# Kernel tuning notes

Hardware: AMD Instinct MI355X
Metric: run time of the kernel (lower is better)

The kernel has to match this reference:

```python
import jax, jax.numpy as jnp
from jax import lax
import numpy as np

D_MODEL = 1024
BATCH = 4
SEQ = 4096
DEPTH = 4
DEC_BATCH = 8
DEC_SEQ = 8192

N_EVEN = (DEPTH + 1) // 2
N_ODD = DEPTH // 2
NORM_EPS = 1e-6
CHUNK = 64
Q_BLOCK = 128

GLA_HEADS = 4
GLA_DK = D_MODEL // 8
GLA_DV = D_MODEL // 4
GLA_LR = 16
GLA_GATE_NORM = 16.0
GLA_K_TOT = GLA_HEADS * GLA_DK
GLA_V_TOT = GLA_HEADS * GLA_DV

POOL_GROUPS = 4
POOL_WINDOWS = (2, 4, 8, 16)
POOL_DG = D_MODEL // 8
POOL_W = POOL_GROUPS * POOL_DG

MLA_HEADS = 8
MLA_NOPE = D_MODEL // 16
MLA_ROPE = D_MODEL // 32
MLA_DV = D_MODEL // 16
MLA_Q_LORA = 3 * D_MODEL // 8
MLA_KV_LORA = D_MODEL // 4
MLA_W = MLA_HEADS * MLA_DV
ROPE_THETA = 10000.0

ML_HEADS = 4
ML_DH = D_MODEL // 8
ML_W = ML_HEADS * ML_DH

E_SPLITS = (GLA_K_TOT, GLA_K_TOT, GLA_V_TOT, GLA_V_TOT, 2 * GLA_LR, POOL_W, POOL_W)
E_COLS = sum(E_SPLITS)
E_OUT = GLA_V_TOT + POOL_W
O_SPLITS = (MLA_Q_LORA, MLA_KV_LORA, MLA_ROPE, MLA_W, ML_W, ML_W, ML_W, ML_W, 4 * ML_HEADS, ML_W)
O_COLS = sum(O_SPLITS)
O_OUT = MLA_W + ML_W


F32 = jnp.float32


def rmsnorm(x, g):
    xf = x.astype(F32)
    y = xf * lax.rsqrt(jnp.mean(xf * xf, axis=-1, keepdims=True) + NORM_EPS) * g.astype(F32)
    return y.astype(x.dtype)


def head_rmsnorm(o, g):
    y = o * lax.rsqrt(jnp.mean(o * o, axis=-1, keepdims=True) + NORM_EPS) * g.astype(F32)
    B, H, S, d = y.shape
    return y.transpose(0, 2, 1, 3).reshape(B, S, H * d)


def split_cols(z, sizes):
    idx = [int(i) for i in np.cumsum(sizes)[:-1]]
    return jnp.split(z, idx, axis=-1)


def to_heads(t, n_heads):
    B, S, _ = t.shape
    return t.reshape(B, S, n_heads, -1).transpose(0, 2, 1, 3)


def flip_seq(t):
    return jnp.flip(t, axis=2)


def chunk_first(t):
    B, H, S = t.shape[:3]
    t = t.reshape(B, H, S // CHUNK, CHUNK, *t.shape[3:])
    return jnp.moveaxis(t, 2, 0)


def chunk_last(t):
    t = jnp.moveaxis(t, 0, 2)
    B, H, N, L = t.shape[:4]
    return t.reshape(B, H, N * L, *t.shape[4:])


def gla_scan(q, k, v, log_a, inclusive):
    B, H, S, dk = q.shape
    dv = v.shape[-1]
    mask = jnp.tril(jnp.ones((CHUNK, CHUNK), bool), 0 if inclusive else -1)

    def step(state, inp):
        qc, kc, vc, ac = inp
        b = jnp.cumsum(ac, axis=-2)
        b_last = b[..., -1:, :]
        qe = qc * jnp.exp(b)
        a = jnp.einsum('bhid,bhjd->bhij', qe, kc * jnp.exp(-b))
        a = jnp.where(mask, a, 0.0)
        o = jnp.einsum('bhij,bhjv->bhiv', a, vc) + jnp.einsum('bhid,bhdv->bhiv', qe, state)
        state = (jnp.exp(b_last)[..., 0, :, None] * state
                 + jnp.einsum('bhjd,bhjv->bhdv', kc * jnp.exp(b_last - b), vc))
        return state, o

    init = jnp.zeros((B, H, dk, dv), F32)
    _, o = lax.scan(step, init, (chunk_first(q), chunk_first(k), chunk_first(v), chunk_first(log_a)))
    return chunk_last(o)


def mlstm_scan(q, k, v, log_i, log_f, inclusive):
    B, H, S, dk = q.shape
    dv = v.shape[-1]
    mask = jnp.tril(jnp.ones((CHUNK, CHUNK), bool), 0 if inclusive else -1)

    def step(carry, inp):
        C, n, m = carry
        qc, kc, vc, li, lf = inp
        b = jnp.cumsum(lf, axis=-1)
        g = b[..., -1]
        d = jnp.where(mask, b[..., :, None] - b[..., None, :] + li[..., None, :], -jnp.inf)
        inter = b + m[..., None]
        m_t = jnp.maximum(inter, jnp.max(d, axis=-1))
        s = jnp.einsum('bhid,bhjd->bhij', qc, kc) * jnp.exp(d - m_t[..., None])
        e = jnp.exp(inter - m_t)
        num = jnp.einsum('bhij,bhjv->bhiv', s, vc) + e[..., None] * jnp.einsum('bhid,bhdv->bhiv', qc, C)
        den = jnp.sum(s, axis=-1) + e * jnp.einsum('bhid,bhd->bhi', qc, n)
        h = num / jnp.maximum(jnp.abs(den), jnp.exp(-m_t))[..., None]
        lw = g[..., None] - b + li
        m_new = jnp.maximum(g + m, jnp.max(lw, axis=-1))
        wk = jnp.exp(lw - m_new[..., None])
        decay = jnp.exp(g + m - m_new)
        C = decay[..., None, None] * C + jnp.einsum('bhj,bhjd,bhjv->bhdv', wk, kc, vc)
        n = decay[..., None] * n + jnp.einsum('bhj,bhjd->bhd', wk, kc)
        return (C, n, m_new), h

    init = (jnp.zeros((B, H, dk, dv), F32), jnp.zeros((B, H, dk), F32), jnp.zeros((B, H), F32))
    _, h = lax.scan(step, init, (chunk_first(q), chunk_first(k), chunk_first(v),
                                 chunk_first(log_i), chunk_first(log_f)))
    return chunk_last(h)


def multiscale_pool(u, pool_w, pool_scale):
    B, S, _ = u.shape
    ug = u.astype(F32).reshape(B, S, POOL_GROUPS, POOL_DG)
    cs = jnp.concatenate([jnp.zeros_like(ug[:, :1]), jnp.cumsum(ug, axis=1)], axis=1)
    pos = jnp.arange(S)
    outs = []
    for gi, w in enumerate(POOL_WINDOWS):
        lo = jnp.clip(pos - w // 2, 0, S)
        hi = jnp.clip(pos + w // 2, 0, S)
        csg = cs[:, :, gi]
        win_sum = jnp.take(csg, hi, axis=1) - jnp.take(csg, lo, axis=1)
        cnt = (hi - lo).astype(F32)[None, :, None]
        outs.append(win_sum / cnt - ug[:, :, gi])
    pooled = jnp.stack(outs, axis=2)
    mixed = jnp.einsum('bsgc,gcd->bsgd', pooled, pool_w.astype(F32)).reshape(B, S, POOL_W)
    return mixed * pool_scale.astype(F32)


def rope_tables(S):
    inv = ROPE_THETA ** (-jnp.arange(0, MLA_ROPE, 2, dtype=F32) / MLA_ROPE)
    ang = jnp.arange(S, dtype=F32)[:, None] * inv[None, :]
    return jnp.cos(ang), jnp.sin(ang)


def apply_rope(x, cos, sin):
    xf = x.astype(F32)
    x1, x2 = jnp.split(xf, 2, axis=-1)
    return jnp.concatenate([x1 * cos - x2 * sin, x2 * cos + x1 * sin], axis=-1).astype(x.dtype)


def mla_attention(q_nope, q_rope, k_nope, k_rope, v):
    B, S, H, _ = q_nope.shape
    scale = (MLA_NOPE + MLA_ROPE) ** -0.5
    nb = S // Q_BLOCK

    def blocks(t):
        return jnp.moveaxis(t.reshape(B, nb, Q_BLOCK, *t.shape[2:]), 1, 0)

    def attend(qs):
        qn, qr = qs
        s = (jnp.einsum('bqhd,bkhd->bhqk', qn, k_nope, preferred_element_type=F32)
             + jnp.einsum('bqhr,bkr->bhqk', qr, k_rope, preferred_element_type=F32)) * scale
        p = jax.nn.softmax(s, axis=-1)
        return jnp.einsum('bhqk,bkhd->bqhd', p.astype(v.dtype), v)

    o = lax.map(attend, (blocks(q_nope), blocks(q_rope)))
    return jnp.moveaxis(o, 0, 1).reshape(B, S, H * MLA_DV)


def even_layer(h, w_in, a_up, a_bias, gla_norm_g, pool_w, pool_scale, w_out):
    B, S, _ = h.shape
    z = h @ w_in
    q, k, v, gla_gate, a_lr, pool_u, pool_gate = split_cols(z, E_SPLITS)
    q = to_heads(q, GLA_HEADS).astype(F32) * GLA_DK ** -0.5
    k = to_heads(k, GLA_HEADS).astype(F32)
    v = to_heads(v, GLA_HEADS).astype(F32)
    lr_f, lr_b = jnp.split(a_lr, 2, axis=-1)
    log_a_f = jax.nn.log_sigmoid((lr_f @ a_up[0] + a_bias[0]).astype(F32)) / GLA_GATE_NORM
    log_a_b = jax.nn.log_sigmoid((lr_b @ a_up[1] + a_bias[1]).astype(F32)) / GLA_GATE_NORM
    log_a_f = to_heads(log_a_f, GLA_HEADS)
    log_a_b = to_heads(log_a_b, GLA_HEADS)
    o = (gla_scan(q, k, v, log_a_f, True)
         + flip_seq(gla_scan(flip_seq(q), flip_seq(k), flip_seq(v), flip_seq(log_a_b), False)))
    gla_out = head_rmsnorm(o, gla_norm_g).astype(h.dtype) * jax.nn.silu(gla_gate)
    pool_out = multiscale_pool(pool_u, pool_w, pool_scale).astype(h.dtype) * jax.nn.silu(pool_gate)
    return jnp.concatenate([gla_out, pool_out], axis=-1) @ w_out


def odd_layer(h, cos, sin, w_in, q_norm_g, q_up, kv_norm_g, kv_up, if_bias, ml_norm_g, w_out):
    B, S, _ = h.shape
    z = h @ w_in
    cq, ckv, k_rope, mla_gate, mq, mk, mv, mo, mif, ml_gate = split_cols(z, O_SPLITS)
    qh = (rmsnorm(cq, q_norm_g) @ q_up).reshape(B, S, MLA_HEADS, MLA_NOPE + MLA_ROPE)
    q_nope, q_rope = qh[..., :MLA_NOPE], qh[..., MLA_NOPE:]
    kvh = (rmsnorm(ckv, kv_norm_g) @ kv_up).reshape(B, S, MLA_HEADS, MLA_NOPE + MLA_DV)
    k_nope, v_mla = kvh[..., :MLA_NOPE], kvh[..., MLA_NOPE:]
    q_rope = apply_rope(q_rope, cos[:, None, :], sin[:, None, :])
    k_rope = apply_rope(k_rope, cos, sin)
    mla_out = mla_attention(q_nope, q_rope, k_nope, k_rope, v_mla) * jax.nn.silu(mla_gate)
    q = to_heads(mq, ML_HEADS).astype(F32)
    k = to_heads(mk, ML_HEADS).astype(F32) * ML_DH ** -0.5
    v = to_heads(mv, ML_HEADS).astype(F32)
    gates = (mif.astype(F32) + if_bias.astype(F32)).reshape(B, S, 4, ML_HEADS).transpose(2, 0, 3, 1)
    li_f, li_b = gates[0], gates[1]
    lf_f, lf_b = jax.nn.log_sigmoid(gates[2]), jax.nn.log_sigmoid(gates[3])
    hm = (mlstm_scan(q, k, v, li_f, lf_f, True)
          + flip_seq(mlstm_scan(flip_seq(q), flip_seq(k), flip_seq(v), flip_seq(li_b), flip_seq(lf_b), False)))
    ml_out = head_rmsnorm(hm, ml_norm_g) * jax.nn.sigmoid(mo.astype(F32))
    ml_out = ml_out.astype(h.dtype) * jax.nn.silu(ml_gate)
    return jnp.concatenate([mla_out.astype(h.dtype), ml_out], axis=-1) @ w_out


def trunk(x, norm_g, final_norm_g, e_w_in, e_gla_a_up, e_gla_a_bias, e_gla_norm_g, e_pool_w,
          e_pool_scale, e_w_out, o_w_in, o_q_norm_g, o_q_up, o_kv_norm_g, o_kv_up, o_if_bias,
          o_mlstm_norm_g, o_w_out):
    S = x.shape[1]
    cos, sin = rope_tables(S)
    for layer in range(DEPTH):
        h = rmsnorm(x, norm_g[layer])
        i = layer // 2
        if layer % 2 == 0:
            y = even_layer(h, e_w_in[i], e_gla_a_up[i], e_gla_a_bias[i], e_gla_norm_g[i],
                           e_pool_w[i], e_pool_scale[i], e_w_out[i])
        else:
            y = odd_layer(h, cos, sin, o_w_in[i], o_q_norm_g[i], o_q_up[i], o_kv_norm_g[i], o_kv_up[i],
                          o_if_bias[i], o_mlstm_norm_g[i], o_w_out[i])
        x = x + y.astype(x.dtype)
    return rmsnorm(x, final_norm_g)


def setup_inputs(seed: int = 0) -> dict:
    key = jax.random.key(seed)
    ks = jax.random.split(key, 24)
# ... rest of the reference not shown
```

## Files before the change

kernel.hip:

```cpp
#include <hip/hip_runtime.h>
#include <hip/hip_cooperative_groups.h>
#include <cstdio>
namespace cg = cooperative_groups;

#ifndef SINGLE_LAUNCH
#define SINGLE_LAUNCH 1
#endif
#ifndef PHMASK
#define PHMASK 0xFFFF
#endif
#define PH_ON(b) ((PHMASK >> (b)) & 1)
#ifndef PROBE_GEMM
#define PROBE_GEMM 0
#endif
#ifndef PROBE_ATTN
#define PROBE_ATTN 0
#endif
#ifndef PROBE_CHAIN
#define PROBE_CHAIN 0
#endif
#ifndef PROBE_A
#define PROBE_A 0
#endif
#ifndef PROBE_B
#define PROBE_B 0
#endif
#ifndef PROBE_MLCHAIN
#define PROBE_MLCHAIN 0
#endif

typedef unsigned short bf16_t;
typedef __attribute__((ext_vector_type(8))) short bf16x8;
typedef __attribute__((ext_vector_type(4))) float f32x4;
typedef __attribute__((ext_vector_type(4))) unsigned short us4;

constexpr int T_TOK = 81920;
constexpr int T_P = 16384;
constexpr int DM = 1024;
constexpr int NE = 4128, NE_PAD = 4352;
constexpr int NO = 4272, NO_PAD = 4352;
constexpr float EPS = 1e-6f;
constexpr int NPHASE = 26;
constexpr int LDS_BYTES = 72 * 1024;

struct Params {
  const float *x_prompt, *x_sample, *norm_g, *final_norm_g, *e_w_in, *e_a_up, *e_a_bias, *e_gla_norm_g,
      *e_pool_w, *e_pool_scale, *e_w_out, *o_w_in, *o_q_norm_g, *o_q_up, *o_kv_norm_g, *o_kv_up, *o_if_bias,
      *o_ml_norm_g, *o_w_out;
  float* out;
  bf16_t *WinE, *WinO, *WoutE, *WoutO, *QupT, *KVupT, *PoolWT, *AupT;
  int* counters;
  unsigned* bar;
  float* SSQ;
  bf16_t *Qb, *Kt, *VtE, *Gb, *LRb, *PUb, *PGb, *TMP, *QEb, *KdTb;
  float* EB;
  bf16_t *CQb, *CKVb, *KRb, *MGb, *MQb, *MKb, *MKt, *MVt, *MOb, *MLGb, *NUMIf, *NUMIb, *Qa, *KNb, *VtA;
  float *MIF, *EBI, *WKg, *DENI, *DEC;
  int ph_lo, ph_hi;
};

typedef __bf16 hbf2 __attribute__((ext_vector_type(2)));
typedef float hf2 __attribute__((ext_vector_type(2)));
__device__ __forceinline__ bf16_t f2bf(float f) {
  __bf16 b = (__bf16)f;
  return __builtin_bit_cast(bf16_t, b);
}
__device__ __forceinline__ unsigned pk2bf(float a, float b) {
  hf2 v = {a, b};
  hbf2 r = __builtin_convertvector(v, hbf2);
  return __builtin_bit_cast(unsigned, r);
}
__device__ __forceinline__ float bf2f(bf16_t b) { return __uint_as_float(((unsigned)b) << 16); }
__device__ __forceinline__ f32x4 mfma16(bf16x8 a, bf16x8 b, f32x4 c) {
  return __builtin_amdgcn_mfma_f32_16x16x32_bf16(a, b, c, 0, 0, 0);
}
__device__ __forceinline__ float logsigmoidf_(float x) { return fminf(x, 0.f) - log1pf(__expf(-fabsf(x))); }
__device__ __forceinline__ float siluf_(float x) { return x / (1.f + __expf(-x)); }
__device__ __forceinline__ float sigmoidf_(float x) { return 1.f / (1.f + __expf(-x)); }
__device__ __forceinline__ int otid() { int t = threadIdx.x; asm volatile("" : "+v"(t)); return t; }
__device__ __forceinline__ float bperm(int srclane, float v) { return __int_as_float(__builtin_amdgcn_ds_bpermute(srclane << 2, __float_as_int(v))); }
__device__ __forceinline__ float sxor(float v, int m, int lane) { return bperm(lane ^ m, v); }
__device__ __forceinline__ bf16x8 zero8() { bf16x8 z = {0, 0, 0, 0, 0, 0, 0, 0}; return z; }
__device__ __forceinline__ f32x4 zero4() { f32x4 z = {0.f, 0.f, 0.f, 0.f}; return z; }

__device__ __forceinline__ int seq_pos(int tok) { return tok < T_P ? (tok & 4095) : ((tok - T_P) & 8191); }
__device__ __forceinline__ const float* xrow(const float* xa, const float* xb, int tok) {
  return tok < T_P ? xa + (long)tok * DM : xb + (long)(tok - T_P) * DM;
}


#define XB_TMO      128
#define XB_XCNT(j)  (256  + 64 * (j))
#define XB_XSUB(j)  (1280 + 64 * (j))
#define XB_XGEN(j)  (2304 + 64 * (j))
#define XB_TOP      3328
#define XB_TOPGEN   3392
#define XCD_BAR_WORDS 3456
#define XB_SPIN_CAP (1u << 22)
#define LAS __attribute__((address_space(3)))
__device__ __forceinline__ unsigned xb_ld(unsigned* p) { return __hip_atomic_load(p, __ATOMIC_RELAXED, __HIP_MEMORY_SCOPE_AGENT); }
__device__ __forceinline__ unsigned xb_add(unsigned* p, unsigned v) { return __hip_atomic_fetch_add(p, v, __ATOMIC_RELAXED, __HIP_MEMORY_SCOPE_AGENT); }
__device__ __forceinline__ unsigned xb_xcc_id() { return (unsigned)__builtin_amdgcn_s_getreg((3 << 11) | 20) & 0xFu; }
#define XB_SPIN(cond, bar) do { unsigned _sp = 0; while (cond) { __builtin_amdgcn_s_sleep(1); \
    if ((++_sp & 255u) == 0u) { if (xb_ld(&(bar)[XB_TMO])) break; if (_sp > XB_SPIN_CAP) { atomicAdd(&(bar)[XB_TMO], 1u); break; } } } } while (0)
struct XcdBarrier { unsigned* bar; unsigned x; volatile LAS unsigned* st; };
__device__ __forceinline__ XcdBarrier xcd_barrier_post(unsigned* bar, volatile LAS unsigned* st) {
  XcdBarrier b; b.bar = bar; b.x = xb_xcc_id(); b.st = st;
  if (threadIdx.x == 0) (void)xb_add(&bar[XB_XCNT(b.x)], 1u);
  return b;
}
__device__ __forceinline__ void xcd_barrier_complete(unsigned* bar, unsigned x, unsigned& nloc, unsigned& nx) {
  const unsigned G = gridDim.x * gridDim.y * gridDim.z;
  unsigned sum, cnt, mine, sp = 0u;
  for (;;) {
    sum = 0u; cnt = 0u; mine = 0u;
#pragma unroll
    for (unsigned j = 0; j < 16; ++j) { const unsigned cc = xb_ld(&bar[XB_XCNT(j)]); sum += cc; cnt += (cc > 0u) ? 1u : 0u; mine = (j == x) ? cc : mine; }
    if (sum == G) break;
    __builtin_amdgcn_s_sleep(1);
    if ((++sp & 255u) == 0u) { if (xb_ld(&bar[XB_TMO])) break; if (sp > XB_SPIN_CAP) { atomicAdd(&bar[XB_TMO], 1u); break; } }
  }
  nloc = mine > 0u ? mine : 1u; nx = cnt > 0u ? cnt : 1u;
}
__device__ __forceinline__ void xcd_barrier(const XcdBarrier& b) {
  asm volatile("s_waitcnt vmcnt(0)" ::: "memory");
  __syncthreads();
  if (threadIdx.x == 0) {
    unsigned* bar = b.bar;
    __builtin_amdgcn_s_waitcnt(0);
    unsigned nloc = b.st[0], nx = b.st[1];
    if (nloc == 0u) { xcd_barrier_complete(bar, b.x, nloc, nx); b.st[0] = nloc; b.st[1] = nx; }
    const unsigned old = xb_add(&bar[XB_XSUB(b.x)], 1u);
    const unsigned gen = old / nloc;
    if (old + 1u == (gen + 1u) * nloc) {
      __builtin_amdgcn_fence(__ATOMIC_RELEASE, "agent");
      asm volatile("s_waitcnt vmcnt(0)" ::: "memory");
      const unsigned og = xb_add(&bar[XB_TOP], 1u);
      const unsigned tg = og / nx;
      if (og + 1u == (tg + 1u) * nx) xb_add(&bar[XB_TOPGEN], 1u);
      else XB_SPIN(xb_ld(&bar[XB_TOPGEN]) == tg, bar);
      __builtin_amdgcn_fence(__ATOMIC_ACQUIRE, "agent");
      xb_add(&bar[XB_XGEN(b.x)], 1u);
      asm volatile("s_waitcnt vmcnt(0)" ::: "memory");
    } else {
      XB_SPIN(xb_ld(&bar[XB_XGEN(b.x)]) == gen, bar);
      __builtin_amdgcn_fence(__ATOMIC_ACQUIRE, "agent");
      asm volatile("s_waitcnt vmcnt(0)" ::: "memory");
    }
  }
  __syncthreads();
}

__device__ __forceinline__ int colmap(int mode, int n) {
  if (mode == 1) {
    if (n < 512) return 2208 + n;
    if (n < 1024) return 1696 + (n - 512);
    if (n < 1408) return n - 1024;
    if (n < 1664) return 384 + (n - 1408);
    if (n < 2176) return 672 + (n - 1664);
    if (n < 2688) return 1184 + (n - 2176);
    if (n < 3200) return 1696 + (n - 2688);
    if (n < 3712) return 2720 + (n - 3200);
    if (n < 4224) return 3248 + (n - 3712);
    if (n < 4256) return 640 + (n - 4224);
// ... 58 lines not shown
      unsigned pk[8];
#pragma unroll
      for (int i = 0; i < 4; ++i) {
        const f32x4 v = *(const f32x4*)(xp + 4 * i);
        ssv += v[0] * v[0] + v[1] * v[1] + v[2] * v[2] + v[3] * v[3];
        pk[2 * i] = pk2bf(v[0], v[1]);
        pk[2 * i + 1] = pk2bf(v[2], v[3]);
      }
      uint4 o0, o1;
      o0.x = pk[0]; o0.y = pk[1]; o0.z = pk[2]; o0.w = pk[3];
      o1.x = pk[4]; o1.y = pk[5]; o1.z = pk[6]; o1.w = pk[7];
      *(uint4*)(p.TMP + (size_t)tok * DM + 16 * lane) = o0;
      *(uint4*)(p.TMP + (size_t)tok * DM + 16 * lane + 8) = o1;
#pragma unroll
      for (int d = 1; d < 64; d <<= 1) ssv += sxor(ssv, d, lane);
      if (lane < 8) p.SSQ[(size_t)tok * 8 + lane] = (lane == 0) ? ssv : 0.f;
    }
  }
}

constexpr int G_LD = 40;
constexpr int G_BUF = (128 + 256) * G_LD;

template <int AMODE, int NI, class Epi>
__device__ __forceinline__ void gemm_phase(int Mtiles, int Ntiles, int K, const bf16_t* __restrict__ Bt, const float* ssq, const float* unused_,
                           const bf16_t* A1, int ld1, int K1, const bf16_t* A2, int ld2, const Epi& epi, char* smem) {
  bf16_t* sbase = (bf16_t*)smem;
  float* sR = (float*)(smem + 70144);
  const int tid = otid(), lane = tid & 63, w = tid >> 6, c = lane & 15, g = lane >> 4;
  const int wm = w >> 1, wn = w & 1;
  const int nk = K / 32;
  const int xcd = blockIdx.x & 7, lb0 = blockIdx.x >> 3, nlb = gridDim.x >> 3;
  const int mper = Mtiles >> 3;
  for (int lt = lb0; lt < mper * Ntiles; lt += nlb) {
    const int mt = xcd * mper + lt / Ntiles, nt = lt % Ntiles;
    constexpr int BN = 32 * NI;
    const int m0 = mt * 128, n0 = nt * BN;
    f32x4 acc[4][NI];
#pragma unroll
    for (int i = 0; i < 4; ++i)
#pragma unroll
      for (int j = 0; j < NI; ++j) acc[i][j] = zero4();
    float ss[2] = {0.f, 0.f};
    bf16x8 ra0[2], ra1[2];
    bf16x8 rb0[NI / 2], rb1[NI / 2];
    const unsigned boff = (unsigned)(tid >> 2) * K + 8 * (tid & 3);
    const bf16_t* bbase = Bt + (size_t)n0 * K;
#define G_LOAD(RA, RB, KT)                                                                          \
  {                                                                                                 \
    const int k0_ = (KT) * 32;                                                                      \
    const bf16_t* base_;                                                                            \
    int ld_;                                                                                        \
    if (k0_ < K1) { base_ = A1 + (size_t)m0 * ld1 + k0_; ld_ = ld1; }                               \
    else { base_ = A2 + (size_t)m0 * ld2 + (k0_ - K1); ld_ = ld2; }                                 \
    _Pragma("unroll") for (int i = 0; i < 2; ++i)                                                   \
      RA[i] = *(const bf16x8*)(base_ + (unsigned)((tid >> 2) + 64 * i) * ld_ + 8 * (tid & 3));      \
    _Pragma("unroll") for (int i = 0; i < NI / 2; ++i)                                              \
      RB[i] = *(const bf16x8*)(bbase + k0_ + boff + (unsigned)(64 * i) * K);                        \
  }
#define G_STORE(RA, RB, BUF)                                                                        \
  {                                                                                                 \
    bf16_t* sA_ = sbase + (BUF) * G_BUF;                                                            \
    bf16_t* sB_ = sA_ + 128 * G_LD;                                                                 \
    _Pragma("unroll") for (int i = 0; i < 2; ++i) {                                                 \
      bf16x8 v = RA[i];                                                                             \
      if constexpr (AMODE == 2) {                                                                   \
        _Pragma("unroll") for (int e = 0; e < 8; ++e) {                                             \
          float f = bf2f((bf16_t)v[e]);                                                             \
          ss[i] += f * f;                                                                           \
        }                                                                                           \
      }                                                                                             \
      *(bf16x8*)(sA_ + ((tid >> 2) + 64 * i) * G_LD + 8 * (tid & 3)) = v;                           \
    }                                                                                               \
    _Pragma("unroll") for (int i = 0; i < NI / 2; ++i)                                              \
      *(bf16x8*)(sB_ + ((tid >> 2) + 64 * i) * G_LD + 8 * (tid & 3)) = RB[i];                       \
  }
#define G_COMPUTE(BUF)                                                                              \
  {                                                                                                 \
    const bf16_t* sA_ = sbase + (BUF) * G_BUF;                                                      \
    const bf16_t* sB_ = sA_ + 128 * G_LD;                                                           \
    bf16x8 af[4];                                                                                   \
    _Pragma("unroll") for (int mi = 0; mi < 4; ++mi)                                                \
      af[mi] = *(const bf16x8*)(sA_ + (wm * 64 + mi * 16 + c) * G_LD + g * 8);                      \
    _Pragma("unroll") for (int ni = 0; ni < NI; ++ni) {                                             \
      bf16x8 bfr = *(const bf16x8*)(sB_ + (wn * (16 * NI) + ni * 16 + c) * G_LD + g * 8);           \
      _Pragma("unroll") for (int mi = 0; mi < 4; ++mi) acc[mi][ni] = mfma16(af[mi], bfr, acc[mi][ni]); \
    }                                                                                               \
  }
    __syncthreads();
    if constexpr (AMODE == 3) {
      if (tid < 128) {
        const f32x4 p0 = *(const f32x4*)(ssq + (size_t)(m0 + tid) * 8);
        const f32x4 p1 = *(const f32x4*)(ssq + (size_t)(m0 + tid) * 8 + 4);
        const float sv = (p0[0] + p0[1]) + (p0[2] + p0[3]) + (p1[0] + p1[1]) + (p1[2] + p1[3]);
        sR[tid] = rsqrtf(sv * (1.f / 1024.f) + EPS);
      }
    }
    G_LOAD(ra0, rb0, 0)
    if (nk > 1) G_LOAD(ra1, rb1, 1)
    G_STORE(ra0, rb0, 0)
    __syncthreads();
    for (int kt = 0; kt < nk; kt += 2) {
      if (kt + 2 < nk) G_LOAD(ra0, rb0, kt + 2)
      G_COMPUTE(0)
      if (kt + 1 < nk) G_STORE(ra1, rb1, 1)
      __syncthreads();
      if (kt + 1 < nk) {
        if (kt + 3 < nk) G_LOAD(ra1, rb1, kt + 3)
        G_COMPUTE(1)
        if (kt + 2 < nk) G_STORE(ra0, rb0, 0)
        __syncthreads();
      }
    }
    if constexpr (AMODE == 2) {
#pragma unroll
      for (int i = 0; i < 2; ++i) {
        float sv = ss[i];
        sv += sxor(sv, 1, lane); sv += sxor(sv, 2, lane);
        if ((tid & 3) == 0) sR[(tid >> 2) + 64 * i] = rsqrtf(sv / (float)K + EPS);
      }
      __syncthreads();
    }
    if constexpr (Epi::staged) {
      bf16_t* sT = sbase;
      const float esc = epi.scale();
      const bool tr = epi.transposed(n0);
      if (tr) {
#pragma unroll
        for (int mi = 0; mi < 4; ++mi) {
          const int row = wm * 64 + mi * 16 + 4 * g;
          const float r0 = sR[row] * esc, r1 = sR[row + 1] * esc, r2 = sR[row + 2] * esc, r3 = sR[row + 3] * esc;
#pragma unroll
          for (int ni = 0; ni < NI; ++ni) {
            uint2 o;
            o.x = pk2bf(acc[mi][ni][0] * r0, acc[mi][ni][1] * r1);
            o.y = pk2bf(acc[mi][ni][2] * r2, acc[mi][ni][3] * r3);
            *(uint2*)(sT + (wn * (16 * NI) + ni * 16 + c) * 136 + row) = o;
          }
        }
      } else {
#pragma unroll
        for (int mi = 0; mi < 4; ++mi) {
          const int row = wm * 64 + mi * 16 + 4 * g;
          const float r0 = sR[row] * esc, r1 = sR[row + 1] * esc, r2 = sR[row + 2] * esc, r3 = sR[row + 3] * esc;
#pragma unroll
          for (int ni = 0; ni < NI; ++ni) {
            bf16_t* d = sT + row * (BN + 8) + wn * (16 * NI) + ni * 16 + c;
            d[0] = f2bf(acc[mi][ni][0] * r0);
            d[BN + 8] = f2bf(acc[mi][ni][1] * r1);
            d[2 * (BN + 8)] = f2bf(acc[mi][ni][2] * r2);
            d[3 * (BN + 8)] = f2bf(acc[mi][ni][3] * r3);
          }
        }
      }
      epi.template direct<NI>(m0, n0, wm, wn, g, c, acc, sR);
      __syncthreads();
      if (tr) {
#pragma unroll 4
        for (int i = 0; i < 2 * NI; ++i) {
          const int id = tid + 256 * i;
          const int col = id >> 4, rc = id & 15;
          bf16x8 v = *(const bf16x8*)(sT + col * 136 + 8 * rc);
          epi.store_t(m0 + 8 * rc, n0 + col, v);
        }
      } else {
#pragma unroll 4
        for (int i = 0; i < 2 * NI; ++i) {
          const int id = tid + 256 * i;
          const int row = id / (4 * NI), cc = id % (4 * NI);
          const bf16_t* sp = sT + row * (BN + 8) + 8 * cc;
          bf16x8 v = *(const bf16x8*)sp;
          epi.store_n(m0 + row, n0 + 8 * cc, v, sp);
        }
      }
    } else {
      float* sF = (float*)smem;
#pragma unroll 1
      for (int half = 0; half < 2; ++half) {
        if (half) __syncthreads();
        if (wm == half) {
#pragma unroll
          for (int mi = 0; mi < 4; ++mi)
#pragma unroll
            for (int ni = 0; ni < NI; ++ni)
#pragma unroll
              for (int j = 0; j < 4; ++j) sF[(mi * 16 + 4 * g + j) * 260 + wn * (16 * NI) + ni * 16 + c] = acc[mi][ni][j];
        }
        __syncthreads();
#pragma unroll 4
        for (int i = 0; i < 16; ++i) {
          const int row = w * 16 + i;
          const int tok = m0 + half * 64 + row;
          const int col = n0 + 4 * lane;
          const f32x4 a = *(const f32x4*)(sF + row * 260 + 4 * lane);
          const f32x4 xo = *(const f32x4*)(xrow(epi.xa, epi.xb, tok) + col);
// ... 152 lines not shown
__device__ __forceinline__ float scan16(float v, int c, int lane) {
  float t;
  t = bperm(lane - 1, v); if (c >= 1) v += t;
  t = bperm(lane - 2, v); if (c >= 2) v += t;
  t = bperm(lane - 4, v); if (c >= 4) v += t;
  t = bperm(lane - 8, v); if (c >= 8) v += t;
  return v;
}

__device__ __forceinline__ float logsig_fast(float x) { return fminf(x, 0.f) - __logf(1.f + __expf(-fabsf(x))); }

__device__ void gla_intra_item(const Params& p, int li, int item, char* smem, bool dry = false) {
  const int tid = otid(), lane = tid & 63, w = tid >> 6, c = lane & 15, g = lane >> 4;
  const int ci = item >> 2, h = item & 3;
  const int tokc = ci * 64;
  const float qscale = 0.08838834764831845f;
  bf16_t* sQe = (bf16_t*)smem;
  bf16_t* sKd = sQe + 64 * 136;
  bf16_t* sA = sKd + 64 * 136;
  us4 q4[2][4];
  bf16_t kk[2][4][4];
#pragma unroll
  for (int dt = 0; dt < 2; ++dt)
#pragma unroll
    for (int tt = 0; tt < 4; ++tt) {
      q4[dt][tt] = *(const us4*)(p.Qb + (size_t)(tokc + 16 * tt + c) * 512 + h * 128 + 32 * w + 16 * dt + 4 * g);
#pragma unroll
      for (int j = 0; j < 4; ++j)
        kk[dt][tt][j] = p.Kt[(size_t)(h * 128 + 32 * w + 16 * dt + 4 * g + j) * T_TOK + tokc + 16 * tt + c];
    }
  __syncthreads();
#pragma unroll
  for (int dir = 0; dir < 2; ++dir) {
    bf16_t* QEd = (dir || dry) ? p.QEb : p.Qb;
    bf16_t* KdTd = (dir || dry) ? p.KdTb : p.Kt;
    bf16x8 aup[2];
    float bias[2][4];
#pragma unroll
    for (int dt = 0; dt < 2; ++dt) {
      aup[dt] = zero8();
      if (g < 2) aup[dt] = *(const bf16x8*)(p.AupT + ((size_t)(li * 2 + dir) * 512 + h * 128 + 32 * w + 16 * dt + c) * 32 + 8 * g);
#pragma unroll
      for (int j = 0; j < 4; ++j) bias[dt][j] = p.e_a_bias[(li * 2 + dir) * 512 + h * 128 + 32 * w + 16 * dt + 4 * g + j];
    }
    f32x4 la[2][4];
#pragma unroll
    for (int tt = 0; tt < 4; ++tt) {
      bf16x8 lrf = zero8();
      if (g < 2) lrf = *(const bf16x8*)(p.LRb + (size_t)(tokc + 16 * tt + c) * 32 + dir * 16 + 8 * g);
#pragma unroll
      for (int dt = 0; dt < 2; ++dt) la[dt][tt] = mfma16(aup[dt], lrf, zero4());
    }
#pragma unroll
    for (int dt = 0; dt < 2; ++dt)
#pragma unroll
      for (int tt = 0; tt < 4; ++tt)
#pragma unroll
        for (int j = 0; j < 4; ++j) la[dt][tt][j] = logsig_fast(la[dt][tt][j] + bias[dt][j]) * (1.f / 16.f);
    f32x4 P[2][4];
    float tot[2][4];
#pragma unroll
    for (int dt = 0; dt < 2; ++dt)
#pragma unroll
      for (int j = 0; j < 4; ++j) {
        float carry = 0.f;
#pragma unroll
        for (int tt = 0; tt < 4; ++tt) {
          float v = scan16(la[dt][tt][j], c, lane) + carry;
          P[dt][tt][j] = v;
          carry = bperm(lane | 15, v);
        }
        tot[dt][j] = carry;
      }
#pragma unroll
    for (int dt = 0; dt < 2; ++dt)
#pragma unroll
      for (int tt = 0; tt < 4; ++tt) {
        us4 qo, ko;
#pragma unroll
        for (int j = 0; j < 4; ++j) {
          const float b = (dir == 0) ? P[dt][tt][j] : (tot[dt][j] - P[dt][tt][j] + la[dt][tt][j]);
          qo[j] = f2bf(bf2f(q4[dt][tt][j]) * __expf(b) * qscale);
          ko[j] = f2bf(bf2f(kk[dt][tt][j]) * __expf(-b));
          KdTd[(size_t)(h * 128 + 32 * w + 16 * dt + 4 * g + j) * T_TOK + tokc + 16 * tt + c] = ko[j];
        }
        *(us4*)(QEd + (size_t)(tokc + 16 * tt + c) * 512 + h * 128 + 32 * w + 16 * dt + 4 * g) = qo;
        *(us4*)(sQe + (16 * tt + c) * 136 + 32 * w + 16 * dt + 4 * g) = qo;
        *(us4*)(sKd + (16 * tt + c) * 136 + 32 * w + 16 * dt + 4 * g) = ko;
      }
    if (c == 0) {
#pragma unroll
      for (int dt = 0; dt < 2; ++dt)
#pragma unroll
        for (int j = 0; j < 4; ++j)
          p.EB[(size_t)(dir * 1280 + ci) * 512 + h * 128 + 32 * w + 16 * dt + 4 * g + j] = __expf(tot[dt][j]);
    }
    __syncthreads();
    f32x4 accA[4];
#pragma unroll
    for (int jt = 0; jt < 4; ++jt) accA[jt] = zero4();
#pragma unroll
    for (int ks = 0; ks < 4; ++ks) {
      bf16x8 aq = *(const bf16x8*)(sQe + (16 * w + c) * 136 + 32 * ks + 8 * g);
#pragma unroll
      for (int jt = 0; jt < 4; ++jt) {
        bf16x8 bk = *(const bf16x8*)(sKd + (16 * jt + c) * 136 + 32 * ks + 8 * g);
        accA[jt] = mfma16(aq, bk, accA[jt]);
      }
    }
#pragma unroll
    for (int jt = 0; jt < 4; ++jt)
#pragma unroll
      for (int j = 0; j < 4; ++j) {
        const int i = 16 * w + 4 * g + j, jj = 16 * jt + c;
        const bool keep = (dir == 0) ? (jj <= i) : (jj > i);
        sA[dir * 64 * 72 + i * 72 + jj] = f2bf(keep ? accA[jt][j] : 0.f);
      }
    __syncthreads();
  }
  bf16x8 af[2][2];
#pragma unroll
  for (int dir = 0; dir < 2; ++dir)
#pragma unroll
    for (int k2 = 0; k2 < 2; ++k2) af[dir][k2] = *(const bf16x8*)(sA + dir * 64 * 72 + (16 * w + c) * 72 + 32 * k2 + 8 * g);
#pragma unroll 4
  for (int vt = 0; vt < 16; ++vt) {
    f32x4 a = zero4();
#pragma unroll
    for (int k2 = 0; k2 < 2; ++k2) {
      bf16x8 vfr = *(const bf16x8*)(p.VtE + (size_t)(h * 256 + 16 * vt + c) * T_TOK + tokc + 32 * k2 + 8 * g);
      a = mfma16(af[0][k2], vfr, a);
      a = mfma16(af[1][k2], vfr, a);
    }
#pragma unroll
    for (int j = 0; j < 4; ++j) p.TMP[(size_t)(tokc + 16 * w + 4 * g + j) * 1024 + h * 256 + 16 * vt + c] = f2bf(a[j]);
  }
}

__device__ __forceinline__ void lds_barrier() { asm volatile("s_waitcnt lgkmcnt(0)\n\ts_barrier" ::: "memory"); }

struct GlaRegs {
  bf16x8 aq[4];
  bf16x8 vf[2][2];
  bf16x8 kf[2][2];
  float eb[2];
  unsigned told[2][4];
};

template <int DIR>
__device__ __forceinline__ void gla_chain_load(const Params& p, int h, int sl, int tokc, int w, int c, int g, GlaRegs& r) {
  const bf16_t* QE = DIR ? p.QEb : p.Qb;
  const bf16_t* KdT = DIR ? p.KdTb : p.Kt;
#pragma unroll
  for (int ks = 0; ks < 4; ++ks) r.aq[ks] = *(const bf16x8*)(QE + (size_t)(tokc + 16 * w + c) * 512 + h * 128 + 32 * ks + 8 * g);
#pragma unroll
  for (int vt = 0; vt < 2; ++vt)
#pragma unroll
    for (int k2 = 0; k2 < 2; ++k2)
      r.vf[vt][k2] = *(const bf16x8*)(p.VtE + (size_t)(h * 256 + sl * 32 + 16 * vt + c) * T_TOK + tokc + 32 * k2 + 8 * g);
#pragma unroll
  for (int dt = 0; dt < 2; ++dt) {
#pragma unroll
    for (int k2 = 0; k2 < 2; ++k2)
      r.kf[dt][k2] = *(const bf16x8*)(KdT + (size_t)(h * 128 + 32 * w + 16 * dt + c) * T_TOK + tokc + 32 * k2 + 8 * g);
    r.eb[dt] = p.EB[(size_t)(DIR * 1280 + (tokc >> 6)) * 512 + h * 128 + 32 * w + 16 * dt + c];
  }
#pragma unroll
  for (int vt = 0; vt < 2; ++vt)
#pragma unroll
    for (int j = 0; j < 4; ++j) r.told[vt][j] = p.TMP[(size_t)(tokc + 16 * w + 4 * g + j) * 1024 + h * 256 + sl * 32 + 16 * vt + c];
}

__device__ __forceinline__ void gla_chain_compute(const Params& p, int h, int sl, int tokc, int w, int c, int g, const GlaRegs& r,
                                                  f32x4 (&S)[2][2], bf16_t* sSt, bool dry, bool reload) {
  unsigned told[2][4];
#pragma unroll
  for (int vt = 0; vt < 2; ++vt)
#pragma unroll
    for (int j = 0; j < 4; ++j) told[vt][j] = r.told[vt][j];
  if (reload) {
#pragma unroll
    for (int vt = 0; vt < 2; ++vt)
#pragma unroll
      for (int j = 0; j < 4; ++j) told[vt][j] = p.TMP[(size_t)(tokc + 16 * w + 4 * g + j) * 1024 + h * 256 + sl * 32 + 16 * vt + c];
  }
#pragma unroll
  for (int vt = 0; vt < 2; ++vt)
#pragma unroll
    for (int dt = 0; dt < 2; ++dt)
#pragma unroll
      for (int j = 0; j < 4; ++j) sSt[(16 * vt + 4 * g + j) * 136 + 32 * w + 16 * dt + c] = f2bf(S[vt][dt][j]);
  lds_barrier();
  f32x4 o[2];
  o[0] = zero4(); o[1] = zero4();
#pragma unroll
  for (int ks = 0; ks < 4; ++ks)
#pragma unroll
    for (int vt = 0; vt < 2; ++vt) {
      bf16x8 sf = *(const bf16x8*)(sSt + (16 * vt + c) * 136 + 32 * ks + 8 * g);
      o[vt] = mfma16(r.aq[ks], sf, o[vt]);
    }
#pragma unroll
  for (int dt = 0; dt < 2; ++dt)
#pragma unroll
    for (int vt = 0; vt < 2; ++vt) {
      f32x4 a = S[vt][dt];
#pragma unroll
      for (int k2 = 0; k2 < 2; ++k2) a = mfma16(r.vf[vt][k2], r.kf[dt][k2], a);
      S[vt][dt] = a * r.eb[dt];
    }
#pragma unroll
  for (int vt = 0; vt < 2; ++vt)
#pragma unroll
    for (int j = 0; j < 4; ++j)
      if (!dry) p.TMP[(size_t)(tokc + 16 * w + 4 * g + j) * 1024 + h * 256 + sl * 32 + 16 * vt + c] = f2bf(bf2f((bf16_t)told[vt][j]) + o[vt][j]);
}

__device__ void gla_chain_item(const Params& p, int li, int item, char* smem, bool dry = false) {
// ... 76 lines not shown
    for (int j = 0; j < 4; ++j) {
      const long addr = (long)(tokc + 16 * w + 4 * g + j) * 512 + d;
      float gt = bf2f(p.PGb[addr]);
      if (!dry) p.PGb[addr] = f2bf(acc[dt][j] * sc * siluf_(gt));
    }
  }
}

__device__ void ml_intra_item(const Params& p, int li, int item, char* smem) {
  const int tid = otid(), lane = tid & 63, w = tid >> 6, c = lane & 15, g = lane >> 4;
  const int ci = item >> 2, h = item & 3;
  const int tokc = ci * 64;
  const float kscale = 0.08838834764831845f;
  bf16_t* sA = (bf16_t*)smem;
  float* sBv = (float*)(sA + 2 * 64 * 72);
  float* sCB = sBv + 128;
  __syncthreads();
  if (w < 2) {
    const int dir = w;
    const float bi = p.o_if_bias[li * 16 + dir * 4 + h];
    const float bff = p.o_if_bias[li * 16 + 8 + dir * 4 + h];
    const float* mf = p.MIF + (size_t)(tokc + lane) * 16;
    const float liv = mf[dir * 4 + h] + bi;
    const float lfv = logsig_fast(mf[8 + dir * 4 + h] + bff);
    float ps = lfv;
#pragma unroll
    for (int d = 1; d < 64; d <<= 1) {
      float t = bperm(lane - d, ps);
      if (lane >= d) ps += t;
    }
    const float total = __int_as_float(__builtin_amdgcn_readlane(__float_as_int(ps), 63));
    const float b = (dir == 0) ? ps : (total - ps + lfv);
    const float cB = liv - b;
    sBv[dir * 64 + lane] = b;
    sCB[dir * 64 + lane] = cB;
    const size_t so = (size_t)(dir * 4 + h) * T_TOK + tokc + lane;
    p.EBI[so] = __expf(b);
    p.WKg[so] = __expf(total + cB) * kscale;
    if (lane == 0) p.DEC[(dir * 4 + h) * 1280 + ci] = __expf(total);
  }
  f32x4 accA[4];
#pragma unroll
  for (int jt = 0; jt < 4; ++jt) accA[jt] = zero4();
#pragma unroll
  for (int ks = 0; ks < 4; ++ks) {
    bf16x8 aq = *(const bf16x8*)(p.MQb + (size_t)(tokc + 16 * w + c) * 512 + h * 128 + 32 * ks + 8 * g);
#pragma unroll
    for (int jt = 0; jt < 4; ++jt) {
      bf16x8 bk = *(const bf16x8*)(p.MKb + (size_t)(tokc + 16 * jt + c) * 512 + h * 128 + 32 * ks + 8 * g);
      accA[jt] = mfma16(aq, bk, accA[jt]);
    }
  }
  __syncthreads();
#pragma unroll
  for (int dir = 0; dir < 2; ++dir)
#pragma unroll
    for (int jt = 0; jt < 4; ++jt)
#pragma unroll
      for (int j = 0; j < 4; ++j) {
        const int i = 16 * w + 4 * g + j, jj = 16 * jt + c;
        const bool keep = (dir == 0) ? (jj <= i) : (jj > i);
        const float sv = keep ? accA[jt][j] * kscale * __expf(sBv[dir * 64 + i] + sCB[dir * 64 + jj]) : 0.f;
        sA[dir * 64 * 72 + i * 72 + jj] = f2bf(sv);
      }
  __syncthreads();
  bf16x8 ones = zero8();
  if (c == 0) {
#pragma unroll
    for (int e = 0; e < 8; ++e) ones[e] = (short)0x3F80;
  }
#pragma unroll
  for (int dir = 0; dir < 2; ++dir) {
    bf16_t* NUMI = dir ? p.NUMIb : p.NUMIf;
    bf16x8 af[2];
#pragma unroll
    for (int k2 = 0; k2 < 2; ++k2) af[k2] = *(const bf16x8*)(sA + dir * 64 * 72 + (16 * w + c) * 72 + 32 * k2 + 8 * g);
    f32x4 dn = zero4();
    dn = mfma16(af[0], ones, dn);
    dn = mfma16(af[1], ones, dn);
    if (c == 0) {
#pragma unroll
      for (int j = 0; j < 4; ++j) p.DENI[(size_t)(dir * 4 + h) * T_TOK + tokc + 16 * w + 4 * g + j] = dn[j];
    }
#pragma unroll 4
    for (int vt = 0; vt < 8; ++vt) {
      f32x4 a = zero4();
#pragma unroll
      for (int k2 = 0; k2 < 2; ++k2) {
        bf16x8 vfr = *(const bf16x8*)(p.MVt + (size_t)(h * 128 + 16 * vt + c) * T_TOK + tokc + 32 * k2 + 8 * g);
        a = mfma16(af[k2], vfr, a);
      }
#pragma unroll
      for (int j = 0; j < 4; ++j) NUMI[(size_t)(tokc + 16 * w + 4 * g + j) * 512 + h * 128 + 16 * vt + c] = f2bf(a[j]);
    }
  }
}

struct MlRegs {
  bf16x8 aq[4];
  bf16x8 vf[2];
  bf16x8 kf[2][2];
  f32x4 wk[2][2];
  f32x4 ebi, deni;
  float dec;
  unsigned numi[4];
};

template <int DIR>
__device__ __forceinline__ void ml_chain_load(const Params& p, int h, int sl, int tokc, int w, int c, int g, MlRegs& r) {
#pragma unroll
  for (int ks = 0; ks < 4; ++ks) r.aq[ks] = *(const bf16x8*)(p.MQb + (size_t)(tokc + 16 * w + c) * 512 + h * 128 + 32 * ks + 8 * g);
#pragma unroll
  for (int k2 = 0; k2 < 2; ++k2)
    r.vf[k2] = *(const bf16x8*)(p.MVt + (size_t)(h * 128 + sl * 16 + c) * T_TOK + tokc + 32 * k2 + 8 * g);
#pragma unroll
  for (int dt = 0; dt < 2; ++dt)
#pragma unroll
    for (int k2 = 0; k2 < 2; ++k2)
      r.kf[dt][k2] = *(const bf16x8*)(p.MKt + (size_t)(h * 128 + 32 * w + 16 * dt + c) * T_TOK + tokc + 32 * k2 + 8 * g);
  const size_t so = (size_t)(DIR * 4 + h) * T_TOK + tokc;
#pragma unroll
  for (int k2 = 0; k2 < 2; ++k2) {
    r.wk[k2][0] = *(const f32x4*)(p.WKg + so + 32 * k2 + 8 * g);
    r.wk[k2][1] = *(const f32x4*)(p.WKg + so + 32 * k2 + 8 * g + 4);
  }
  r.ebi = *(const f32x4*)(p.EBI + so + 16 * w + 4 * g);
  r.deni = *(const f32x4*)(p.DENI + so + 16 * w + 4 * g);
  r.dec = p.DEC[(DIR * 4 + h) * 1280 + (tokc >> 6)];
  const bf16_t* NUMI = DIR ? p.NUMIb : p.NUMIf;
#pragma unroll
  for (int j = 0; j < 4; ++j) r.numi[j] = NUMI[(size_t)(tokc + 16 * w + 4 * g + j) * 512 + h * 128 + sl * 16 + c];
}

template <int DIR>
__device__ __forceinline__ void ml_chain_compute(const Params& p, int h, int sl, int tokc, int lane, int w, int c, int g, const MlRegs& r,
                                                 f32x4 (&C)[2][2], bf16_t* sCt, bool dry) {
  bf16_t* NUMI = DIR ? p.NUMIb : p.NUMIf;
  unsigned numi[4];
#pragma unroll
  for (int j = 0; j < 4; ++j) numi[j] = r.numi[j];
#pragma unroll
  for (int vt = 0; vt < 2; ++vt)
#pragma unroll
    for (int dt = 0; dt < 2; ++dt)
#pragma unroll
      for (int j = 0; j < 4; ++j) sCt[(16 * vt + 4 * g + j) * 136 + 32 * w + 16 * dt + c] = f2bf(C[vt][dt][j]);
  bf16x8 vfw[2][2];
#pragma unroll
  for (int k2 = 0; k2 < 2; ++k2) {
    float wv[8];
#pragma unroll
    for (int e = 0; e < 4; ++e) { wv[e] = r.wk[k2][0][e]; wv[4 + e] = r.wk[k2][1][e]; }
#pragma unroll
    for (int e = 0; e < 8; ++e) vfw[0][k2][e] = (short)f2bf(bf2f((bf16_t)r.vf[k2][e]) * wv[e]);
#pragma unroll
    for (int e = 0; e < 8; ++e) vfw[1][k2][e] = (c == 0) ? (short)f2bf(wv[e]) : (short)0;
  }
  lds_barrier();
  f32x4 o2[2];
  o2[0] = zero4(); o2[1] = zero4();
#pragma unroll
  for (int ks = 0; ks < 4; ++ks)
#pragma unroll
    for (int vt = 0; vt < 2; ++vt) {
      bf16x8 cf = *(const bf16x8*)(sCt + (16 * vt + c) * 136 + 32 * ks + 8 * g);
      o2[vt] = mfma16(r.aq[ks], cf, o2[vt]);
    }
#pragma unroll
  for (int dt = 0; dt < 2; ++dt)
#pragma unroll
    for (int vt = 0; vt < 2; ++vt) {
      f32x4 a = C[vt][dt] * r.dec;
#pragma unroll
      for (int k2 = 0; k2 < 2; ++k2) a = mfma16(vfw[vt][k2], r.kf[dt][k2], a);
      C[vt][dt] = a;
    }
#pragma unroll
// ... 39 lines not shown
  {                                                                                                 \
    const long kb = tok0 + (KT) * 64;                                                               \
    rk0 = *(const bf16x8*)(p.KNb + (kb + (tid >> 3)) * 512 + head * 64 + 8 * (tid & 7));            \
    rk1 = *(const bf16x8*)(p.KNb + (kb + 32 + (tid >> 3)) * 512 + head * 64 + 8 * (tid & 7));       \
    rkr = *(const bf16x8*)(p.KRb + (kb + (tid >> 2)) * 32 + 8 * (tid & 3));                          \
    rv0 = *(const bf16x8*)(p.VtA + (long)(head * 64 + (tid >> 3)) * T_TOK + kb + 8 * (tid & 7));     \
    rv1 = *(const bf16x8*)(p.VtA + (long)(head * 64 + 32 + (tid >> 3)) * T_TOK + kb + 8 * (tid & 7)); \
  }
__device__ void attn_item(const Params& p, int item, char* smem, bool dry = false) {
  const int tid = otid(), lane = tid & 63, w = tid >> 6, c = lane & 15, g = lane >> 4;
  int s, head, qb;
  {
    const int x = item / 320, t = item % 320;
    if (t < 256) { const int pair = x + 8 * (t >> 5); qb = t & 31; s = 4 + (pair >> 3); head = pair & 7; }
    else { const int t2 = t - 256; const int pair = x + 8 * (t2 >> 4); qb = t2 & 15; s = pair >> 3; head = pair & 7; }
  }
  const int tok0 = s < 4 ? s * 4096 : T_P + (s - 4) * 8192;
  const int len = s < 4 ? 4096 : 8192;
  const int nkv = len / 64;
  bf16_t* sK = (bf16_t*)smem;
  bf16_t* sVt = sK + 64 * 104;
  const int qrow0 = tok0 + qb * 256 + 64 * w;
  bf16_t* sQr = sVt + 64 * 72;
  bf16x8 qf[4][2];
#pragma unroll
  for (int nt = 0; nt < 4; ++nt) {
#pragma unroll
    for (int ks = 0; ks < 2; ++ks)
      qf[nt][ks] = *(const bf16x8*)(p.Qa + (long)(qrow0 + 16 * nt + c) * 768 + head * 96 + 32 * ks + 8 * g);
    bf16x8 qr = *(const bf16x8*)(p.Qa + (long)(qrow0 + 16 * nt + c) * 768 + head * 96 + 64 + 8 * g);
    *(bf16x8*)(sQr + ((w * 4 + nt) * 64 + lane) * 8) = qr;
  }
  f32x4 ot[4][4];
#pragma unroll
  for (int vt = 0; vt < 4; ++vt)
#pragma unroll
    for (int nt = 0; nt < 4; ++nt) ot[vt][nt] = zero4();
  float mrun[4] = {-1e30f, -1e30f, -1e30f, -1e30f}, lrun[4] = {0.f, 0.f, 0.f, 0.f};
  bf16x8 rk0, rk1, rkr, rv0, rv1;
  ATTN_GLOAD(0)
  for (int kt = 0; kt < nkv; ++kt) {
    __syncthreads();
    *(bf16x8*)(sK + (tid >> 3) * 104 + 8 * (tid & 7)) = rk0;
    *(bf16x8*)(sK + (32 + (tid >> 3)) * 104 + 8 * (tid & 7)) = rk1;
    *(bf16x8*)(sK + (tid >> 2) * 104 + 64 + 8 * (tid & 3)) = rkr;
    *(bf16x8*)(sVt + (tid >> 3) * 72 + 8 * (tid & 7)) = rv0;
    *(bf16x8*)(sVt + (32 + (tid >> 3)) * 72 + 8 * (tid & 7)) = rv1;
    __syncthreads();
    if (kt + 1 < nkv) ATTN_GLOAD(kt + 1)
#pragma unroll 1
    for (int half = 0; half < 2; ++half) {
      f32x4 st[2][4];
#pragma unroll
      for (int k4 = 0; k4 < 2; ++k4)
#pragma unroll
        for (int nt = 0; nt < 4; ++nt) st[k4][nt] = zero4();
#pragma unroll
      for (int ks = 0; ks < 2; ++ks)
#pragma unroll
        for (int k4 = 0; k4 < 2; ++k4) {
          bf16x8 kf = *(const bf16x8*)(sK + (32 * half + 16 * k4 + c) * 104 + 32 * ks + 8 * g);
#pragma unroll
          for (int nt = 0; nt < 4; ++nt) st[k4][nt] = mfma16(kf, qf[nt][ks], st[k4][nt]);
        }
      {
        bf16x8 kr0 = *(const bf16x8*)(sK + (32 * half + c) * 104 + 64 + 8 * g);
        bf16x8 kr1 = *(const bf16x8*)(sK + (32 * half + 16 + c) * 104 + 64 + 8 * g);
#pragma unroll
        for (int nt = 0; nt < 4; ++nt) {
          bf16x8 qr = *(const bf16x8*)(sQr + ((w * 4 + nt) * 64 + lane) * 8);
          st[0][nt] = mfma16(kr0, qr, st[0][nt]);
          st[1][nt] = mfma16(kr1, qr, st[1][nt]);
        }
      }
      __builtin_amdgcn_sched_barrier(0);
      bf16x8 pb[4];
#pragma unroll
      for (int nt = 0; nt < 4; ++nt) {
        float mx = -1e30f;
#pragma unroll
        for (int k4 = 0; k4 < 2; ++k4)
#pragma unroll
          for (int j = 0; j < 4; ++j) mx = fmaxf(mx, st[k4][nt][j]);
        mx = fmaxf(mx, sxor(mx, 16, lane));
        mx = fmaxf(mx, sxor(mx, 32, lane));
        const float mn = fmaxf(mrun[nt], mx);
        const float alpha = __builtin_amdgcn_exp2f(mrun[nt] - mn);
        mrun[nt] = mn;
        float psum = 0.f;
#pragma unroll
        for (int k4 = 0; k4 < 2; ++k4)
#pragma unroll
          for (int j = 0; j < 4; ++j) {
            float pv = __builtin_amdgcn_exp2f(st[k4][nt][j] - mn);
            st[k4][nt][j] = pv;
            psum += pv;
          }
        lrun[nt] = lrun[nt] * alpha + psum;
#pragma unroll
        for (int vt = 0; vt < 4; ++vt) ot[vt][nt] = ot[vt][nt] * alpha;
        typedef __attribute__((ext_vector_type(4))) unsigned u32x4;
        u32x4 pk;
        pk[0] = pk2bf(st[0][nt][0], st[0][nt][1]);
        pk[1] = pk2bf(st[0][nt][2], st[0][nt][3]);
        pk[2] = pk2bf(st[1][nt][0], st[1][nt][1]);
        pk[3] = pk2bf(st[1][nt][2], st[1][nt][3]);
        pb[nt] = __builtin_bit_cast(bf16x8, pk);
      }
      __builtin_amdgcn_sched_barrier(0);
#pragma unroll
      for (int vt = 0; vt < 4; ++vt) {
        us4 lo = *(const us4*)(sVt + (16 * vt + c) * 72 + 32 * half + 4 * g);
        us4 hi = *(const us4*)(sVt + (16 * vt + c) * 72 + 32 * half + 16 + 4 * g);
        bf16x8 av;
#pragma unroll
        for (int e = 0; e < 4; ++e) { av[e] = (short)lo[e]; av[4 + e] = (short)hi[e]; }
#pragma unroll
        for (int nt = 0; nt < 4; ++nt) ot[vt][nt] = mfma16(av, pb[nt], ot[vt][nt]);
      }
    }
  }
#pragma unroll
  for (int nt = 0; nt < 4; ++nt) {
    float lt = lrun[nt];
    lt += sxor(lt, 16, lane);
    lt += sxor(lt, 32, lane);
    const float inv = 1.f / lt;
    const long tok = qrow0 + 16 * nt + c;
#pragma unroll
    for (int vt = 0; vt < 4; ++vt) {
      bf16_t* gp = p.MGb + tok * 512 + head * 64 + 16 * vt + 4 * g;
      us4 gt = *(const us4*)gp;
      us4 o;
#pragma unroll
      for (int j = 0; j < 4; ++j) o[j] = f2bf(ot[vt][nt][j] * inv * siluf_(bf2f(gt[j])));
      if (!dry) *(us4*)gp = o;
    }
  }
}

__device__ void phase_gla_combine(const Params& p, int li, bool dry = false) {
  const int tid_ = otid(); const int lane = tid_ & 63, w = tid_ >> 6;
  for (int tok = blockIdx.x * 4 + w; tok < T_TOK; tok += gridDim.x * 4) {
    const bf16_t* tp = p.TMP + (long)tok * 1024 + 16 * lane;
    bf16_t* gp = p.Gb + (long)tok * 1024 + 16 * lane;
    bf16x8 o0 = *(const bf16x8*)tp, o1 = *(const bf16x8*)(tp + 8);
    bf16x8 g0 = *(const bf16x8*)gp, g1 = *(const bf16x8*)(gp + 8);
    float ov[16], gv[16];
#pragma unroll
    for (int e = 0; e < 8; ++e) {
      ov[e] = bf2f((bf16_t)o0[e]); ov[8 + e] = bf2f((bf16_t)o1[e]);
      gv[e] = bf2f((bf16_t)g0[e]); gv[8 + e] = bf2f((bf16_t)g1[e]);
    }
    float ss = 0.f;
#pragma unroll
    for (int e = 0; e < 16; ++e) ss += ov[e] * ov[e];
    ss += sxor(ss, 1, lane); ss += sxor(ss, 2, lane); ss += sxor(ss, 4, lane); ss += sxor(ss, 8, lane);
    const float rs = rsqrtf(ss * (1.f / 256.f) + EPS);
    const float* ng = p.e_gla_norm_g + li * 256 + ((16 * lane) & 255);
    bf16x8 r0, r1;
#pragma unroll
    for (int e = 0; e < 8; ++e) {
      r0[e] = (short)f2bf(ov[e] * rs * ng[e] * siluf_(gv[e]));
      r1[e] = (short)f2bf(ov[8 + e] * rs * ng[8 + e] * siluf_(gv[8 + e]));
    }
    if (!dry) { *(bf16x8*)gp = r0;
    *(bf16x8*)(gp + 8) = r1; }
  }
// ... 230 lines not shown
```

Measured before the change: 16.65 ms.

## Stage scattered global stores through LDS, prefetch B fragments, use permlane row max

Several independent micro-optimisations are bundled together. Per-element strided global stores of transposed K, GLA output and mLSTM numerators are replaced by writes into shared memory followed by coalesced 16-byte global stores. The GEMM inner loop now double-buffers the B fragment loads, and the K-loop is simplified by always issuing clamped loads instead of branching. The softmax row-max reduction uses permlane16/32 swap instead of ds_bpermute. These changes add extra LDS traffic and barriers, and can issue redundant loads at the end of the K-loop.

```diff
diff --git a/kernel.hip b/kernel.hip
--- a/kernel.hip
+++ b/kernel.hip
@@ -80,6 +80,13 @@
 __device__ __forceinline__ int otid() { int t = threadIdx.x; asm volatile("" : "+v"(t)); return t; }
 __device__ __forceinline__ float bperm(int srclane, float v) { return __int_as_float(__builtin_amdgcn_ds_bpermute(srclane << 2, __float_as_int(v))); }
 __device__ __forceinline__ float sxor(float v, int m, int lane) { return bperm(lane ^ m, v); }
+typedef unsigned u32x2_t __attribute__((ext_vector_type(2)));
+__device__ __forceinline__ float rowmax4(float v) {
+  u32x2_t r = __builtin_amdgcn_permlane16_swap(__float_as_uint(v), __float_as_uint(v), false, false);
+  v = fmaxf(__uint_as_float(r[0]), __uint_as_float(r[1]));
+  r = __builtin_amdgcn_permlane32_swap(__float_as_uint(v), __float_as_uint(v), false, false);
+  return fmaxf(__uint_as_float(r[0]), __uint_as_float(r[1]));
+}
 __device__ __forceinline__ bf16x8 zero8() { bf16x8 z = {0, 0, 0, 0, 0, 0, 0, 0}; return z; }
 __device__ __forceinline__ f32x4 zero4() { f32x4 z = {0.f, 0.f, 0.f, 0.f}; return z; }
 
@@ -304,9 +311,12 @@
     bf16x8 af[4];                                                                                   \
     _Pragma("unroll") for (int mi = 0; mi < 4; ++mi)                                                \
       af[mi] = *(const bf16x8*)(sA_ + (wm * 64 + mi * 16 + c) * G_LD + g * 8);                      \
+    bf16x8 bq[2];                                                                                   \
+    bq[0] = *(const bf16x8*)(sB_ + (wn * (16 * NI) + c) * G_LD + g * 8);                            \
     _Pragma("unroll") for (int ni = 0; ni < NI; ++ni) {                                             \
-      bf16x8 bfr = *(const bf16x8*)(sB_ + (wn * (16 * NI) + ni * 16 + c) * G_LD + g * 8);           \
-      _Pragma("unroll") for (int mi = 0; mi < 4; ++mi) acc[mi][ni] = mfma16(af[mi], bfr, acc[mi][ni]); \
+      if (ni + 1 < NI)                                                                              \
+        bq[(ni + 1) & 1] = *(const bf16x8*)(sB_ + (wn * (16 * NI) + (ni + 1) * 16 + c) * G_LD + g * 8); \
+      _Pragma("unroll") for (int mi = 0; mi < 4; ++mi) acc[mi][ni] = mfma16(af[mi], bq[ni & 1], acc[mi][ni]); \
     }                                                                                               \
   }
     __syncthreads();
@@ -319,20 +329,18 @@
       }
     }
     G_LOAD(ra0, rb0, 0)
-    if (nk > 1) G_LOAD(ra1, rb1, 1)
+    G_LOAD(ra1, rb1, 1)
     G_STORE(ra0, rb0, 0)
     __syncthreads();
     for (int kt = 0; kt < nk; kt += 2) {
-      if (kt + 2 < nk) G_LOAD(ra0, rb0, kt + 2)
+      G_LOAD(ra0, rb0, min(kt + 2, nk - 1))
       G_COMPUTE(0)
-      if (kt + 1 < nk) G_STORE(ra1, rb1, 1)
+      G_STORE(ra1, rb1, 1)
       __syncthreads();
-      if (kt + 1 < nk) {
-        if (kt + 3 < nk) G_LOAD(ra1, rb1, kt + 3)
-        G_COMPUTE(1)
-        if (kt + 2 < nk) G_STORE(ra0, rb0, 0)
-        __syncthreads();
-      }
+      G_LOAD(ra1, rb1, min(kt + 3, nk - 1))
+      G_COMPUTE(1)
+      if (kt + 2 < nk) G_STORE(ra0, rb0, 0)
+      __syncthreads();
     }
     if constexpr (AMODE == 2) {
 #pragma unroll
@@ -651,7 +659,6 @@
           const float b = (dir == 0) ? P[dt][tt][j] : (tot[dt][j] - P[dt][tt][j] + la[dt][tt][j]);
           qo[j] = f2bf(bf2f(q4[dt][tt][j]) * __expf(b) * qscale);
           ko[j] = f2bf(bf2f(kk[dt][tt][j]) * __expf(-b));
-          KdTd[(size_t)(h * 128 + 32 * w + 16 * dt + 4 * g + j) * T_TOK + tokc + 16 * tt + c] = ko[j];
         }
         *(us4*)(QEd + (size_t)(tokc + 16 * tt + c) * 512 + h * 128 + 32 * w + 16 * dt + 4 * g) = qo;
         *(us4*)(sQe + (16 * tt + c) * 136 + 32 * w + 16 * dt + 4 * g) = qo;
@@ -665,6 +672,15 @@
           p.EB[(size_t)(dir * 1280 + ci) * 512 + h * 128 + 32 * w + 16 * dt + 4 * g + j] = __expf(tot[dt][j]);
     }
     __syncthreads();
+#pragma unroll
+    for (int i = 0; i < 4; ++i) {
+      const int id = tid + 256 * i;
+      const int d = id & 127, c8 = id >> 7;
+      bf16x8 v;
+#pragma unroll
+      for (int e = 0; e < 8; ++e) v[e] = (short)sKd[(8 * c8 + e) * 136 + d];
+      *(bf16x8*)(KdTd + (size_t)(h * 128 + d) * T_TOK + tokc + 8 * c8) = v;
+    }
     f32x4 accA[4];
 #pragma unroll
     for (int jt = 0; jt < 4; ++jt) accA[jt] = zero4();
@@ -692,6 +708,7 @@
   for (int dir = 0; dir < 2; ++dir)
 #pragma unroll
     for (int k2 = 0; k2 < 2; ++k2) af[dir][k2] = *(const bf16x8*)(sA + dir * 64 * 72 + (16 * w + c) * 72 + 32 * k2 + 8 * g);
+  bf16_t* sO = (bf16_t*)smem;
 #pragma unroll 4
   for (int vt = 0; vt < 16; ++vt) {
     f32x4 a = zero4();
@@ -702,7 +719,14 @@
       a = mfma16(af[1][k2], vfr, a);
     }
 #pragma unroll
-    for (int j = 0; j < 4; ++j) p.TMP[(size_t)(tokc + 16 * w + 4 * g + j) * 1024 + h * 256 + 16 * vt + c] = f2bf(a[j]);
+    for (int j = 0; j < 4; ++j) sO[(16 * w + 4 * g + j) * 264 + 16 * vt + c] = f2bf(a[j]);
+  }
+  __syncthreads();
+#pragma unroll
+  for (int i = 0; i < 8; ++i) {
+    const int id = tid + 256 * i;
+    const int row = id >> 5, c8 = id & 31;
+    *(bf16x8*)(p.TMP + (size_t)(tokc + row) * 1024 + h * 256 + 8 * c8) = *(const bf16x8*)(sO + row * 264 + 8 * c8);
   }
 }
 
@@ -945,6 +969,7 @@
 #pragma unroll
       for (int j = 0; j < 4; ++j) p.DENI[(size_t)(dir * 4 + h) * T_TOK + tokc + 16 * w + 4 * g + j] = dn[j];
     }
+    bf16_t* sO = sA + 2 * 64 * 72 + 512;
 #pragma unroll 4
     for (int vt = 0; vt < 8; ++vt) {
       f32x4 a = zero4();
@@ -954,8 +979,16 @@
         a = mfma16(af[k2], vfr, a);
       }
 #pragma unroll
-      for (int j = 0; j < 4; ++j) NUMI[(size_t)(tokc + 16 * w + 4 * g + j) * 512 + h * 128 + 16 * vt + c] = f2bf(a[j]);
-    }
+      for (int j = 0; j < 4; ++j) sO[(16 * w + 4 * g + j) * 136 + 16 * vt + c] = f2bf(a[j]);
+    }
+    __syncthreads();
+#pragma unroll
+    for (int i = 0; i < 4; ++i) {
+      const int id = tid + 256 * i;
+      const int row = id >> 4, c8 = id & 15;
+      *(bf16x8*)(NUMI + (size_t)(tokc + row) * 512 + h * 128 + 8 * c8) = *(const bf16x8*)(sO + row * 136 + 8 * c8);
+    }
+    __syncthreads();
   }
 }
 
@@ -1161,8 +1194,7 @@
         for (int k4 = 0; k4 < 2; ++k4)
 #pragma unroll
           for (int j = 0; j < 4; ++j) mx = fmaxf(mx, st[k4][nt][j]);
-        mx = fmaxf(mx, sxor(mx, 16, lane));
-        mx = fmaxf(mx, sxor(mx, 32, lane));
+        mx = rowmax4(mx);
         const float mn = fmaxf(mrun[nt], mx);
         const float alpha = __builtin_amdgcn_exp2f(mrun[nt] - mn);
         mrun[nt] = mn;
```

Measured after the change: 16.44 ms. Within noise of the previous version (-1.3%).
